# Optimization experiments

Measured on AMD Instinct MI355X. Metric: run time of the kernel, lower is better.

## Reference

```python
"""Hybrid decoder block: parallel differential-attention and chunked spatial-gating branches merged by learned sigmoid gates.

Inputs (float32): x (BATCH, SEQ, D_MODEL) plus per-layer parameters stacked on a leading DEPTH axis.
Output: (BATCH, SEQ, D_MODEL), the final-RMSNormed residual stream.

Per layer:
  h = RMSNorm(x)
  [q, k, v, z_a, u, v_b, z_b, g_a, g_b] = h @ W_in   (one combined input projection)
  branch A: causal differential attention with ALiBi, per-head RMSNorm * (1 - lambda_init), times SiLU(z_a)
  branch B: gMLP spatial gating over causal 128-position chunks, GELU(u) * (W_s LN(GELU(v_b)) + b), times SiLU(z_b)
  merged = sigmoid(g_a) * (A @ W_a) + sigmoid(g_b) * (B @ W_b)
  x = x + merged @ W_out
Finally, y = RMSNorm(x).
"""
import jax, jax.numpy as jnp
from jax import lax
import numpy as np

D_MODEL = 1024
BATCH = 4
SEQ = 4096
DEPTH = 1

N_HEADS_A = 8
HEAD_DIM_A = 64
V_DIM_A = 2 * HEAD_DIM_A
QK_WIDTH_A = N_HEADS_A * 2 * HEAD_DIM_A
WIDTH_A = N_HEADS_A * V_DIM_A
Q_BLOCK = 128
CHUNK = 128
N_GROUPS_B = 8
GROUP_DIM_B = 128
WIDTH_B = N_GROUPS_B * GROUP_DIM_B
SECTION_SIZES = (QK_WIDTH_A, QK_WIDTH_A, WIDTH_A, WIDTH_A, WIDTH_B, WIDTH_B, WIDTH_B, D_MODEL, D_MODEL)
IN_WIDTH = 3 * QK_WIDTH_A + WIDTH_A + 3 * WIDTH_B + 2 * D_MODEL
EPS = 1e-6
SUBLN_EPS = 1e-5
NEG_INF = -1e30


def rms_norm(x, g, eps=EPS):
    xf = x.astype(jnp.float32)
    y = xf * lax.rsqrt(jnp.mean(xf * xf, axis=-1, keepdims=True) + eps)
    return (y * g.astype(jnp.float32)).astype(x.dtype)


def layer_norm(x, g, b, eps=EPS):
    xf = x.astype(jnp.float32)
    mu = jnp.mean(xf, axis=-1, keepdims=True)
    var = jnp.mean(jnp.square(xf - mu), axis=-1, keepdims=True)
    y = (xf - mu) * lax.rsqrt(var + eps)
    return (y * g.astype(jnp.float32) + b.astype(jnp.float32)).astype(x.dtype)


def alibi_slopes(n_heads):
    return 2.0 ** (-8.0 * jnp.arange(1, n_heads + 1, dtype=jnp.float32) / n_heads)


def diff_attention(q, k, v, lam, slopes):
    B, S, H, _, dh = q.shape
    nb = S // Q_BLOCK
    scale = HEAD_DIM_A ** -0.5
    q_blocks = q.reshape(B, nb, Q_BLOCK, H, 2, dh).transpose(1, 0, 2, 3, 4, 5)
    k_pos = jnp.arange(S)

    def one_block(args):
        qi, i = args
        q_pos = i * Q_BLOCK + jnp.arange(Q_BLOCK)
        dist_i = q_pos[:, None] - k_pos[None, :]
        causal = dist_i >= 0
        s = jnp.einsum('bqhmd,bkhmd->bhmqk', qi, k,
                       preferred_element_type=jnp.float32) * scale
        s = s - slopes[None, :, None, None, None] * dist_i.astype(jnp.float32)
        s = jnp.where(causal, s, NEG_INF)
        p = jax.nn.softmax(s, axis=-1)
        a = p[:, :, 0] - lam * p[:, :, 1]
        return jnp.einsum('bhqk,bkhe->bqhe', a.astype(v.dtype), v)

    o = lax.map(one_block, (q_blocks, jnp.arange(nb)))
    return o.transpose(1, 0, 2, 3, 4).reshape(B, S, H, v.shape[-1])


def spatial_gating(u, vb, ln_g, ln_b, w_s, b_s):
    B, S, _ = u.shape
    nc = S // CHUNK
    vn = layer_norm(vb, ln_g, ln_b)
    vr = vn.reshape(B, nc, CHUNK, N_GROUPS_B, GROUP_DIM_B)
    tri = jnp.tril(jnp.ones((CHUNK, CHUNK), dtype=w_s.dtype))
    w_causal = w_s * tri[None]
    mixed = jnp.einsum('gts,bcsgd->bctgd', w_causal, vr) + b_s.T[None, None, :, :, None]
    return u * mixed.reshape(B, S, WIDTH_B)


def setup_inputs(seed: int = 0) -> dict:
    key = jax.random.key(seed)
    ks = jax.random.split(key, 20)
    f32 = jnp.float32
    nrm = lambda k, shp, s: jax.random.normal(k, shp, f32) * s
    return {
        "x": jax.random.normal(ks[0], (BATCH, SEQ, D_MODEL), f32),
        "norm_g": 1.0 + nrm(ks[1], (DEPTH, D_MODEL), 0.02),
        "w_in": nrm(ks[2], (DEPTH, D_MODEL, IN_WIDTH), D_MODEL ** -0.5),
        "lam_q1": nrm(ks[3], (DEPTH, HEAD_DIM_A), 0.1),
        "lam_k1": nrm(ks[4], (DEPTH, HEAD_DIM_A), 0.1),
        "lam_q2": nrm(ks[5], (DEPTH, HEAD_DIM_A), 0.1),
        "lam_k2": nrm(ks[6], (DEPTH, HEAD_DIM_A), 0.1),
        "subln_g": 1.0 + nrm(ks[7], (DEPTH, V_DIM_A), 0.02),
        "ln_b_g": 1.0 + nrm(ks[8], (DEPTH, WIDTH_B), 0.02),
        "ln_b_b": nrm(ks[9], (DEPTH, WIDTH_B), 0.02),
        "w_s": nrm(ks[10], (DEPTH, N_GROUPS_B, CHUNK, CHUNK), CHUNK ** -0.5),
        "b_s": 1.0 + nrm(ks[11], (DEPTH, N_GROUPS_B, CHUNK), 0.02),
        "w_a": nrm(ks[12], (DEPTH, WIDTH_A, D_MODEL), WIDTH_A ** -0.5),
        "w_b": nrm(ks[13], (DEPTH, WIDTH_B, D_MODEL), WIDTH_B ** -0.5),
        "w_out": nrm(ks[14], (DEPTH, D_MODEL, D_MODEL), D_MODEL ** -0.5),
        "final_g": 1.0 + nrm(ks[15], (D_MODEL,), 0.02),
    }


def reference(x, norm_g, w_in, lam_q1, lam_k1, lam_q2, lam_k2, subln_g, ln_b_g, ln_b_b,
              w_s, b_s, w_a, w_b, w_out, final_g):
    B, S, D = x.shape
    slopes = alibi_slopes(N_HEADS_A)
    split_idx = [int(i) for i in np.cumsum(SECTION_SIZES)[:-1]]
    for l in range(DEPTH):
        h = rms_norm(x, norm_g[l])
        proj = jnp.einsum('bsd,dc->bsc', h, w_in[l])
        q, k, v, z_a, u, vb, z_b, g_a, g_b = jnp.split(proj, split_idx, axis=-1)

        lam_init = 0.8 - 0.6 * np.exp(-0.3 * l)
        lam = (jnp.exp(jnp.sum(lam_q1[l].astype(jnp.float32) * lam_k1[l].astype(jnp.float32)))
               - jnp.exp(jnp.sum(lam_q2[l].astype(jnp.float32) * lam_k2[l].astype(jnp.float32)))
               + lam_init)
        qh = q.reshape(B, S, N_HEADS_A, 2, HEAD_DIM_A)
        kh = k.reshape(B, S, N_HEADS_A, 2, HEAD_DIM_A)
        vh = v.reshape(B, S, N_HEADS_A, V_DIM_A)
        o = diff_attention(qh, kh, vh, lam, slopes)
        o = rms_norm(o, subln_g[l], SUBLN_EPS) * (1.0 - lam_init)
        y_a = o.reshape(B, S, WIDTH_A) * jax.nn.silu(z_a)

        y_b = spatial_gating(jax.nn.gelu(u), jax.nn.gelu(vb), ln_b_g[l], ln_b_b[l],
                             w_s[l], b_s[l]) * jax.nn.silu(z_b)

        merged = (jax.nn.sigmoid(g_a) * jnp.einsum('bsc,cd->bsd', y_a, w_a[l])
                  + jax.nn.sigmoid(g_b) * jnp.einsum('bsc,cd->bsd', y_b, w_b[l]))
        x = x + jnp.einsum('bsd,de->bse', merged, w_out[l])
    return rms_norm(x, final_g)
```

## Files before the change

### kernel.hip

```cpp
#include <hip/hip_runtime.h>
#include <hip/hip_cooperative_groups.h>
#include <cstdio>
#include <cstdint>
#include <cmath>
namespace cg = cooperative_groups;
namespace pg8 {
#define PG8_LAS __attribute__((address_space(3)))
typedef unsigned short bf16_t;
typedef short bf16x8 __attribute__((ext_vector_type(8)));
typedef float f32x4 __attribute__((ext_vector_type(4)));
typedef unsigned u32x4 __attribute__((ext_vector_type(4)));
constexpr int BM = 256, BK = 64, HALF = 128, HTB = HALF * BK * 2  , STAGE_BYTES = 8 * HTB, NXCD = 8, WGM = 8;

__host__ __device__ __forceinline__ int lds_byte(int r, int c) { const int st = (r >> 4) * 2 + (c >> 5), rr = r & 15, cc = c & 31, ob = rr * 64 + cc * 2; return st * 1024 + (ob ^ (((ob >> 9) & 1) << 5)); }
__host__ __device__ __forceinline__ void stage_rc(int b, int& R, int& C) { const int st = b / 1024, sb = b % 1024, swz = sb ^ (((sb >> 9) & 1) << 5); R = (st >> 1) * 16 + swz / 64; C = (st & 1) * 32 + (swz % 64) / 2; }
__host__ __device__ __forceinline__ int perm32(int rho) { const int n = rho >> 4, i = rho & 15; return 8 * (i >> 2) + 4 * n + (i & 3); }

struct Unit { int pm, pn; };
struct Gemm { const bf16_t* A; const bf16_t* Bt; int M, N, K; };

struct StaticOrder {
    int nM, nN, nwg, G, c;
    __host__ __device__ void init(int M, int N, int G_, int c_) { nM = M / BM; nN = N / BM; nwg = nM * nN; G = G_; c = c_; }
    __host__ __device__ bool next(int i, Unit& u) const {
// ... 48 lines not shown
    const char* cA = (const char*)g.A + (size_t)cur.pm * tstep; const char* cB = (const char*)g.Bt + (size_t)cur.pn * tstep;
    S.a_ready(cur);
    if constexpr (SP2) {
        PG8_STAGE(PG8_SB(0, 0), cB, voffB); PG8_STAGE(PG8_SB(0, 1), cB + hstep, voffB); PG8_STAGE(PG8_SA(0, 0), cA, voffA); PG8_STAGE(PG8_SA(0, 1), cA + hstep, voffA);
        if (wr == 1) PG8_BAR;
        PG8_WAIT_V(2); PG8_BAR;
        PG8_STAGE(PG8_SB(1, 0), cB + kstep, voffB); PG8_STAGE(PG8_SA(1, 0), cA + kstep, voffA); PG8_STAGE(PG8_SB(1, 1), cB + hstep + kstep, voffB);
        PG8_WAIT_V(6); PG8_BAR;
    } else {
        PG8_STAGE(PG8_SB(0, 0), cB, voffB); PG8_STAGE(PG8_SA(0, 0), cA, voffA); PG8_STAGE(PG8_SB(0, 1), cB + hstep, voffB); PG8_STAGE(PG8_SA(0, 1), cA + hstep, voffA);
        if (wr == 1) PG8_BAR;
        PG8_WAIT_V(4); PG8_BAR;
        PG8_STAGE(PG8_SB(1, 0), cB + kstep, voffB); PG8_STAGE(PG8_SA(1, 0), cA + kstep, voffA); PG8_STAGE(PG8_SB(1, 1), cB + hstep + kstep, voffB);
        PG8_WAIT_V(6); PG8_BAR;
    }
    for (;;) {
        const bool has_next = S.next(ui + 1, nxt);
        const char* nA = has_next ? (const char*)g.A + (size_t)nxt.pm * tstep : cA; const char* nB = has_next ? (const char*)g.Bt + (size_t)nxt.pn * tstep : cB;
        for (int t = 0; t < nt; t += 2) {
            const bool last = (t == nt - 2);
            const char* a1 = cA + (size_t)(t + 1) * kstep;
            const char* a2 = last ? nA : cA + (size_t)(t + 2) * kstep; const char* b2 = last ? nB : cB + (size_t)(t + 2) * kstep;
            const char* a3 = a2 + kstep; const char* b3 = b2 + kstep;
            if (last && has_next) S.a_ready(nxt);
            if constexpr (SP2) {
            PG8_LDB(B0, 0, 0); PG8_LDB(B1, 0, 1); PG8_SCHED; PG8_LDA(At, 0, 0); PG8_STAGE(PG8_SA(1, 1), a1 + hstep, voffA);
            PG8_WAIT_V(8); PG8_WAIT_L(0); PG8_BAR; PG8_MMA(0, 0, At, B0); PG8_MMA(0, 1, At, B1); PG8_BAR; PG8_SCHED;
            PG8_LDA(At, 0, 1); PG8_STAGE(PG8_SB(0, 0), b2, voffB); PG8_STAGE(PG8_SB(0, 1), b2 + hstep, voffB); PG8_STAGE(PG8_SA(0, 0), a2, voffA);
            PG8_WAIT_V(8); PG8_WAIT_L(0); PG8_BAR; PG8_MMA(1, 0, At, B0); PG8_MMA(1, 1, At, B1); PG8_BAR; PG8_SCHED;
            PG8_LDB(B0, 1, 0); PG8_LDB(B1, 1, 1); PG8_SCHED; PG8_LDA(At, 1, 0); PG8_STAGE(PG8_SA(0, 1), a2 + hstep, voffA);
            PG8_WAIT_V(8); PG8_WAIT_L(0); PG8_BAR; PG8_MMA(0, 0, At, B0); PG8_MMA(0, 1, At, B1); PG8_BAR; PG8_SCHED;
            PG8_LDA(At, 1, 1); PG8_STAGE(PG8_SB(1, 0), b3, voffB); PG8_STAGE(PG8_SB(1, 1), b3 + hstep, voffB); PG8_STAGE(PG8_SA(1, 0), a3, voffA);
            PG8_WAIT_V(8); PG8_WAIT_L(0); PG8_BAR; PG8_MMA(1, 0, At, B0); PG8_MMA(1, 1, At, B1); PG8_BAR; PG8_SCHED;
            } else {
            PG8_LDB(B0, 0, 0); PG8_SCHED; PG8_LDA(At, 0, 0); PG8_STAGE(PG8_SA(1, 1), a1 + hstep, voffA);
            PG8_WAIT_L(8); PG8_BAR; PG8_WAIT_L(0); PG8_MMA(0, 0, At, B0); PG8_BAR; PG8_SCHED;
            PG8_LDB(B1, 0, 1); PG8_STAGE(PG8_SB(0, 0), b2, voffB);
            PG8_BAR; PG8_WAIT_L(0); PG8_MMA(0, 1, At, B1); PG8_BAR;
            PG8_LDA(At, 0, 1); PG8_STAGE(PG8_SA(0, 0), a2, voffA);
            PG8_BAR; PG8_WAIT_L(0); PG8_MMA(1, 0, At, B0); PG8_BAR; PG8_SCHED;
            PG8_STAGE(PG8_SB(0, 1), b2 + hstep, voffB);
            PG8_WAIT_V(6); PG8_BAR; PG8_MMA(1, 1, At, B1); PG8_BAR;
            PG8_LDB(B0, 1, 0); PG8_SCHED; PG8_LDA(At, 1, 0); PG8_STAGE(PG8_SA(0, 1), a2 + hstep, voffA);
            PG8_WAIT_L(8); PG8_BAR; PG8_WAIT_L(0); PG8_MMA(0, 0, At, B0); PG8_BAR; PG8_SCHED;
            PG8_LDB(B1, 1, 1); PG8_STAGE(PG8_SB(1, 0), b3, voffB);
            PG8_BAR; PG8_WAIT_L(0); PG8_MMA(0, 1, At, B1); PG8_BAR;
            PG8_LDA(At, 1, 1); PG8_STAGE(PG8_SA(1, 0), a3, voffA);
            PG8_BAR; PG8_WAIT_L(0); PG8_MMA(1, 0, At, B0); PG8_BAR; PG8_SCHED;
            PG8_STAGE(PG8_SB(1, 1), b3 + hstep, voffB);
            PG8_WAIT_V(6); PG8_BAR; PG8_MMA(1, 1, At, B1); PG8_BAR;
            }
        }
        if constexpr (ALIGN_EPI) { if (wr == 0) PG8_BAR; }
        if constexpr (!Epi::AFTER_DRAIN) { E(acc, cur, wr, wc, fr, fq); S.done(cur); }
        if (!has_next) break;
#pragma unroll
        for (int a = 0; a < 2; ++a)
#pragma unroll
            for (int b = 0; b < 2; ++b)
#pragma unroll
                for (int m = 0; m < 4; ++m)
#pragma unroll
                    for (int n = 0; n < 2; ++n) acc[a][b][m][n] = (f32x4){0.f, 0.f, 0.f, 0.f};
        cur = nxt; cA = nA; cB = nB; ++ui;
        if constexpr (ALIGN_EPI) { if (wr == 1) PG8_BAR; }
    }
    PG8_WAIT_V(0);
    if constexpr (!ALIGN_EPI) { if (wr == 0) PG8_BAR; }
    PG8_BAR;
    if constexpr (Epi::AFTER_DRAIN) { E.fused(acc, cur, wr, wc, fr, fq, lds, wid, lane); S.done(cur); }
#undef PG8_SA
#undef PG8_SB
#undef PG8_STAGE
#undef PG8_LDA
#undef PG8_LDB
#undef PG8_MMA
#undef PG8_WAIT_V
#undef PG8_WAIT_L
#undef PG8_BAR
#undef PG8_SCHED
}
}

#ifndef MK_N_LAUNCHES
#define MK_N_LAUNCHES 1
#endif
#ifndef PROBE_SEQ
#define PROBE_SEQ 0, 1, 2, 3, 4, 5
#endif
constexpr int NB = 4, SEQ = 4096, DM = 1024, M = NB * SEQ, NIN = 9216;
constexpr int NWAVES = 8, NTHREADS = 512, N_PHASES = 6;
constexpr size_t MiB = 1u << 20;
constexpr size_t WS_CTL = 0, WS_WS = 1 * MiB, WS_PART = 2 * MiB, WS_PART2 = 4 * MiB, WS_WTA = 6 * MiB, WS_WTB = 8 * MiB, WS_WTO = 10 * MiB,
                 WS_WTIN = 12 * MiB, WS_H = 32 * MiB, WS_Q = 64 * MiB, WS_K = 96 * MiB, WS_V = 128 * MiB, WS_ZA = 160 * MiB, WS_UZ = 192 * MiB,
                 WS_GV = 224 * MiB, WS_END = 256 * MiB;
constexpr int RING_BYTES = 131072, LDS_BYTES = 147456, LDSCTL_OFF = RING_BYTES, MISC_OFF = LDSCTL_OFF + 320;
constexpr size_t CTL_ZERO_BYTES = 65536, CW_BAR = 4096, WS_LAM = 65536;
constexpr float QSCALE = 0.125f * 1.4426950408889634f;
constexpr float LOG2E = 1.4426950408889634f;

#define LAS __attribute__((address_space(3)))
typedef unsigned short bf16;
typedef unsigned v4u __attribute__((ext_vector_type(4)));
typedef unsigned v2u __attribute__((ext_vector_type(2)));
typedef float f32x4 __attribute__((ext_vector_type(4)));
typedef float f32x2 __attribute__((ext_vector_type(2)));
typedef float f32x16 __attribute__((ext_vector_type(16)));
typedef short bf16x8 __attribute__((ext_vector_type(8)));
typedef short s16x4 __attribute__((ext_vector_type(4)));
typedef __bf16 bf16x2_t __attribute__((ext_vector_type(2)));

__device__ __forceinline__ unsigned pk2(float lo, float hi) { f32x2 v = {lo, hi}; bf16x2_t b = __builtin_convertvector(v, bf16x2_t); return __builtin_bit_cast(unsigned, b); }
__device__ __forceinline__ float bflo(unsigned u) { return __uint_as_float(u << 16); }
__device__ __forceinline__ float bfhi(unsigned u) { return __uint_as_float(u & 0xffff0000u); }
__device__ __forceinline__ float fast_sigmoid(float x) { return __builtin_amdgcn_rcpf(1.f + __builtin_amdgcn_exp2f(-LOG2E * x)); }
__device__ __forceinline__ float silu_f(float x) { return x * fast_sigmoid(x); }
__device__ __forceinline__ float gelu_tanh_f(float x) { return x * fast_sigmoid(1.5957691216057308f * (x + 0.044715f * x * x * x)); }
__device__ __forceinline__ float wave_sum(float v) {
#pragma unroll
    for (int o = 1; o < 64; o <<= 1) v += __shfl_xor(v, o);
    return v;
}
__device__ __forceinline__ int crow(int r, int hi) { return (r & 3) + 8 * (r >> 2) + 4 * hi; }

struct EpiInProj {
    static constexpr bool PERM = true, AFTER_DRAIN = false;
    bf16 *Q, *K, *V, *ZA, *UZ, *GV, *GA, *GB; float* part;
    template <int ACT> __device__ __forceinline__ void plain(const pg8::f32x4 (&acc)[2][2][4][2], bf16* base, int row0, int col0, int pn, int wc, int fq) const {
#pragma unroll
        for (int ai = 0; ai < 2; ++ai)
#pragma unroll
            for (int m = 0; m < 4; ++m) {
                const int row = row0 + ai * 128 + m * 16; bf16* rowp = base + (size_t)row * DM + col0;
                float s1 = 0.f, s2 = 0.f;
#pragma unroll
                for (int bj = 0; bj < 2; ++bj) {
                    float v[8];
#pragma unroll
                    for (int j = 0; j < 4; ++j) { v[j] = acc[ai][bj][m][0][j]; v[4 + j] = acc[ai][bj][m][1][j]; }
#pragma unroll
                    for (int j = 0; j < 8; ++j) {
                        if (ACT == 1) v[j] *= QSCALE;
                        if (ACT == 2) v[j] = silu_f(v[j]);
                        if (ACT == 3) { v[j] = gelu_tanh_f(v[j]); s1 += v[j]; s2 += v[j] * v[j]; }
                        if (ACT == 4) v[j] = fast_sigmoid(v[j]);
                    }
                    v4u w; w.x = pk2(v[0], v[1]); w.y = pk2(v[2], v[3]); w.z = pk2(v[4], v[5]); w.w = pk2(v[6], v[7]);
                    *(v4u*)(rowp + bj * 128) = w;
                }
                if (ACT == 3) {
                    s1 += __shfl_xor(s1, 16); s1 += __shfl_xor(s1, 32); s2 += __shfl_xor(s2, 16); s2 += __shfl_xor(s2, 32);
                    if (fq == 0) *(f32x2*)(part + ((size_t)row * 16 + (pn - 24) * 4 + wc) * 2) = (f32x2){s1, s2};
                }
            }
    }
    __device__ __forceinline__ void operator()(const pg8::f32x4 (&acc)[2][2][4][2], const pg8::Unit& u, int wr, int wc, int fr, int fq) const {
        const int pn = u.pn, row0 = u.pm * 256 + wr * 64 + fr, cw = wc * 32 + 8 * fq;
        if (pn >= 16 && pn < 24) {
            const int j = pn - 16;
#pragma unroll
            for (int ai = 0; ai < 2; ++ai)
#pragma unroll
                for (int m = 0; m < 4; ++m) {
                    const int row = row0 + ai * 128 + m * 16; float v[8];
#pragma unroll
                    for (int n = 0; n < 2; ++n)
#pragma unroll
                        for (int e = 0; e < 4; ++e) v[4 * n + e] = gelu_tanh_f(acc[ai][0][m][n][e]) * silu_f(acc[ai][1][m][n][e]);
                    v4u w; w.x = pk2(v[0], v[1]); w.y = pk2(v[2], v[3]); w.z = pk2(v[4], v[5]); w.w = pk2(v[6], v[7]);
                    *(v4u*)(UZ + (size_t)row * DM + j * 128 + cw) = w;
                }
            return;
        }
        const int sec = pn >> 2, col0 = (pn & 3) * 256 + cw;
        if (sec == 0) plain<1>(acc, Q, row0, col0, pn, wc, fq);
        else if (sec == 1) plain<0>(acc, K, row0, col0, pn, wc, fq);
        else if (sec == 2) plain<0>(acc, V, row0, col0, pn, wc, fq);
        else if (sec == 3) plain<2>(acc, ZA, row0, col0, pn, wc, fq);
        else if (sec == 6) plain<3>(acc, GV, row0, col0, pn, wc, fq);
        else if (sec == 7) plain<4>(acc, GA, row0, col0, pn, wc, fq);
        else plain<4>(acc, GB, row0, col0, pn, wc, fq);
    }
};
struct EpiMerge1 {
    static constexpr bool PERM = true, AFTER_DRAIN = false;
    const bf16* G; float* T;
    __device__ __forceinline__ void operator()(const pg8::f32x4 (&acc)[2][2][4][2], const pg8::Unit& u, int wr, int wc, int fr, int fq) const {
        const int row0 = u.pm * 256 + wr * 64 + fr, col0 = u.pn * 256 + wc * 32 + 8 * fq;
#pragma unroll
        for (int ai = 0; ai < 2; ++ai)
#pragma unroll
            for (int m = 0; m < 4; ++m)
#pragma unroll
                for (int bj = 0; bj < 2; ++bj) {
                    const size_t off = (size_t)(row0 + ai * 128 + m * 16) * DM + col0 + bj * 128;
                    const v4u g = *(const v4u*)(G + off);
                    f32x4 t0 = acc[ai][bj][m][0], t1 = acc[ai][bj][m][1];
                    t0[0] *= bflo(g.x); t0[1] *= bfhi(g.x); t0[2] *= bflo(g.y); t0[3] *= bfhi(g.y);
                    t1[0] *= bflo(g.z); t1[1] *= bfhi(g.z); t1[2] *= bflo(g.w); t1[3] *= bfhi(g.w);
                    *(f32x4*)(T + off) = t0; *(f32x4*)(T + off + 4) = t1;
                }
    }
};
struct EpiMerge2 {
    static constexpr bool PERM = true, AFTER_DRAIN = false;
    const bf16* G; const float* T; bf16* O;
    __device__ __forceinline__ void operator()(const pg8::f32x4 (&acc)[2][2][4][2], const pg8::Unit& u, int wr, int wc, int fr, int fq) const {
        const int row0 = u.pm * 256 + wr * 64 + fr, col0 = u.pn * 256 + wc * 32 + 8 * fq;
#pragma unroll
        for (int ai = 0; ai < 2; ++ai)
#pragma unroll
            for (int m = 0; m < 4; ++m)
#pragma unroll
                for (int bj = 0; bj < 2; ++bj) {
                    const size_t off = (size_t)(row0 + ai * 128 + m * 16) * DM + col0 + bj * 128;
                    const v4u g = *(const v4u*)(G + off);
                    f32x4 t0 = *(const f32x4*)(T + off), t1 = *(const f32x4*)(T + off + 4);
                    const f32x4 a0 = acc[ai][bj][m][0], a1 = acc[ai][bj][m][1];
                    t0[0] += a0[0] * bflo(g.x); t0[1] += a0[1] * bfhi(g.x); t0[2] += a0[2] * bflo(g.y); t0[3] += a0[3] * bfhi(g.y);
                    t1[0] += a1[0] * bflo(g.z); t1[1] += a1[1] * bfhi(g.z); t1[2] += a1[2] * bflo(g.w); t1[3] += a1[3] * bfhi(g.w);
                    v4u w; w.x = pk2(t0[0], t0[1]); w.y = pk2(t0[2], t0[3]); w.z = pk2(t1[0], t1[1]); w.w = pk2(t1[2], t1[3]);
                    *(v4u*)(O + off) = w;
                }
    }
};
struct EpiOut {
    static constexpr bool PERM = false, AFTER_DRAIN = false;
    const float* X; float* O; float* part2;
    __device__ __forceinline__ void operator()(const pg8::f32x4 (&acc)[2][2][4][2], const pg8::Unit& u, int wr, int wc, int fr, int fq) const {
        const int row0 = u.pm * 256 + wr * 64 + fr, col0 = u.pn * 256 + wc * 32 + 4 * fq;
#pragma unroll
        for (int ai = 0; ai < 2; ++ai)
#pragma unroll
            for (int m = 0; m < 4; ++m) {
                const int row = row0 + ai * 128 + m * 16; float s2 = 0.f;
#pragma unroll
                for (int bj = 0; bj < 2; ++bj)
#pragma unroll
                    for (int n = 0; n < 2; ++n) {
                        const size_t off = (size_t)row * DM + col0 + bj * 128 + n * 16;
                        const f32x4 v = *(const f32x4*)(X + off) + acc[ai][bj][m][n];
                        s2 += (v[0] * v[0] + v[1] * v[1]) + (v[2] * v[2] + v[3] * v[3]);
                        *(f32x4*)(O + off) = v;
                    }
                s2 += __shfl_xor(s2, 16); s2 += __shfl_xor(s2, 32);
                if (fq == 0) part2[(size_t)row * 16 + u.pn * 4 + wc] = s2;
            }
    }
};

__device__ __forceinline__ int win_src_col(int n) {
    const int pn = n >> 8, cc = n & 255;
    if (pn < 16) return n;
    if (pn < 24) { const int j = pn - 16; return cc < 128 ? 4096 + 128 * j + cc : 6144 + 128 * j + (cc - 128); }
    if (pn < 28) return 5120 + (n - 24 * 256);
    return 7168 + (n - 28 * 256);
}
__device__ __forceinline__ void p0_transpose_item(const float* W, int K, int N, bf16* WT, bool permute, LAS float* scr, int item, int lane) {
    const int nblk = N / 32, kb = item / nblk, nb = item % nblk, k0 = 64 * kb, n0 = 32 * nb;
    const int n0s = permute ? win_src_col(n0) : n0;
#pragma unroll 8
    for (int i = 0; i < 32; ++i) { const int kk = 2 * i + (lane >> 5); scr[kk * 33 + (lane & 31)] = W[(size_t)(k0 + kk) * N + n0s + (lane & 31)]; }
    asm volatile("s_waitcnt lgkmcnt(0)" ::: "memory");
    const int c = lane & 7;
#pragma unroll
    for (int j = 0; j < 4; ++j) { const int n = (lane >> 3) + 8 * j; const LAS float* s = scr + (8 * c) * 33 + n;
        v4u o; o.x = pk2(s[0 * 33], s[1 * 33]); o.y = pk2(s[2 * 33], s[3 * 33]); o.z = pk2(s[4 * 33], s[5 * 33]); o.w = pk2(s[6 * 33], s[7 * 33]);
        *(v4u*)(WT + (size_t)(n0 + n) * K + k0 + 8 * c) = o; }
    asm volatile("s_waitcnt lgkmcnt(0)" ::: "memory");
}

struct Args { const float* in[16]; float* out; unsigned char* ws; int ph_lo, ph_hi; };

__device__ __forceinline__ void p0_prologue(const Args& a, LAS unsigned char* lds, int vcu, int G, int wave, int lane) {
    unsigned char* ws = a.ws;
    LAS float* scr = (LAS float*)(lds + wave * 16384);
    const int gw = vcu * NWAVES + wave, NGW = G * NWAVES;
    constexpr int I_IN = (DM / 64) * (NIN / 32), I_SQ = (DM / 64) * (DM / 32);
    constexpr int NITEMS = I_IN + 3 * I_SQ;
    for (int it = gw; it < NITEMS; it += NGW) {
// ... 27 lines not shown
namespace att {
constexpr int L_K = 0, L_V = 16384, L_WSF = 49152, L_ST = 53248, L_END = L_ST + 65536;
__device__ __forceinline__ s16x4 vtr(const LAS unsigned char* p) { typedef short v4i16_t __attribute__((ext_vector_type(4))); return __builtin_bit_cast(s16x4, __builtin_amdgcn_ds_read_tr16_b64_v4i16((LAS v4i16_t*)p)); }
#define MFMA32(a, b, c) __builtin_amdgcn_mfma_f32_32x32x16_bf16((a), (b), (c), 0, 0, 0)

#define SBAR() __builtin_amdgcn_sched_barrier(0)
#define CINIT16(P, S, C) asm volatile( \
    "v_mov_b32 %0, %17\n\tv_add_f32 %1, %16, %17\n\tv_fmamk_f32 %2, %16, 0x40000000, %17\n\tv_fmamk_f32 %3, %16, 0x40400000, %17\n\t" \
    "v_fmamk_f32 %4, %16, 0x41000000, %17\n\tv_fmamk_f32 %5, %16, 0x41100000, %17\n\tv_fmamk_f32 %6, %16, 0x41200000, %17\n\tv_fmamk_f32 %7, %16, 0x41300000, %17\n\t" \
    "v_fmamk_f32 %8, %16, 0x41800000, %17\n\tv_fmamk_f32 %9, %16, 0x41880000, %17\n\tv_fmamk_f32 %10, %16, 0x41900000, %17\n\tv_fmamk_f32 %11, %16, 0x41980000, %17\n\t" \
    "v_fmamk_f32 %12, %16, 0x41c00000, %17\n\tv_fmamk_f32 %13, %16, 0x41c80000, %17\n\tv_fmamk_f32 %14, %16, 0x41d00000, %17\n\tv_fmamk_f32 %15, %16, 0x41d80000, %17\n\ts_nop 1" \
    : "=&v"(P[0]), "=&v"(P[1]), "=&v"(P[2]), "=&v"(P[3]), "=&v"(P[4]), "=&v"(P[5]), "=&v"(P[6]), "=&v"(P[7]), \
      "=&v"(P[8]), "=&v"(P[9]), "=&v"(P[10]), "=&v"(P[11]), "=&v"(P[12]), "=&v"(P[13]), "=&v"(P[14]), "=&v"(P[15]) \
    : "v"(S), "v"(C))
__device__ __forceinline__ void glds16(const void* gsrc, unsigned lds_dst) { unsigned keep;
    asm volatile("s_mov_b32 %0, m0\n\ts_mov_b32 m0, %2\n\ts_nop 0\n\tglobal_load_lds_dwordx4 %1, off\n\ts_mov_b32 m0, %0" : "=&s"(keep) : "v"(gsrc), "s"(lds_dst) : "memory"); }
#define MX3(a, b, c) __builtin_fmaxf(__builtin_fmaxf((a), (b)), (c))
__device__ __forceinline__ void sweep(f32x16 (&o)[4], const bf16* Qm, const bf16* Km, const bf16* Vh, int q0, int NT, float sl, LAS unsigned char* lds, int tid, int wid, int lane, int r32, int hi) {
    const int q0w = q0 + wid * 32, qrow = q0w + r32;
    bf16x8 qr[4];
#pragma unroll
    for (int d0 = 0; d0 < 4; ++d0) qr[d0] = *(const bf16x8*)(Qm + (size_t)qrow * DM + d0 * 16 + hi * 8);
#pragma unroll
    for (int e = 0; e < 4; ++e)
#pragma unroll
        for (int i = 0; i < 16; ++i) o[e][i] = 0.f;
    float mhat = 0.f, lsum = 0.f;
    LAS float* wsf = (LAS float*)(lds + L_WSF) + wid * 64;
    const unsigned koff = (unsigned)(lane * DM + wid * 8);
    const unsigned voff0 = (unsigned)((16 * (wid & 3) + (lane >> 2)) * DM + (wid >> 2) * 32 + (lane & 3) * 8), voff1 = voff0 + 64;
#define ATT_STAGE(tt, bb) do { const bf16* Kt_ = Km + (size_t)(tt) * 64 * DM; const bf16* Vt_ = Vh + (size_t)(tt) * 64 * DM; \
        glds16(Kt_ + koff, ldsb + L_K + (bb) * 8192 + wid * 1024); glds16(Vt_ + voff0, ldsb + L_V + (bb) * 16384 + wid * 1024); glds16(Vt_ + voff1, ldsb + L_V + (bb) * 16384 + 8192 + wid * 1024); } while (0)
    const unsigned ldsb = (unsigned)(uintptr_t)lds;
    ATT_STAGE(0, 0);
    asm volatile("s_waitcnt vmcnt(0)" ::: "memory");
    __syncthreads();
    const int voff = ((lane >> 4) & 1) * 32 + (lane & 3) * 8 + (4 * hi + ((lane & 15) >> 2)) * 64;
    for (int t = 0; t < NT; ++t) {
        const int buf = t & 1;
        if (t + 1 < NT) ATT_STAGE(t + 1, buf ^ 1);
        if (64 * t <= q0w + 31) {
            const LAS unsigned char* Kb = lds + L_K + buf * 8192 + hi * 1024 + r32 * 16;
            const LAS unsigned char* Vb = lds + L_V + buf * 16384 + voff;
            bf16x8 kf[8];
#pragma unroll
            for (int d0 = 0; d0 < 4; ++d0) { kf[2 * d0] = *(const LAS bf16x8*)(Kb + d0 * 2048); kf[2 * d0 + 1] = *(const LAS bf16x8*)(Kb + d0 * 2048 + 512); }
            const float cb0 = sl * (float)(64 * t + 4 * hi - q0w) - mhat, cb1 = cb0 + 32.f * sl;
            f32x16 p0, p1;
            CINIT16(p0, sl, cb0); CINIT16(p1, sl, cb1);
            SBAR();
#pragma unroll
            for (int d0 = 0; d0 < 4; ++d0) { p0 = MFMA32(kf[2 * d0], qr[d0], p0); p1 = MFMA32(kf[2 * d0 + 1], qr[d0], p1); }
            s16x4 vl[2][4], vh[2][4];
#pragma unroll
            for (int e = 0; e < 2; ++e)
#pragma unroll
                for (int s = 0; s < 4; ++s) { vl[e][s] = vtr(Vb + e * 4096 + s * 1024); vh[e][s] = vtr(Vb + e * 4096 + s * 1024 + 512); }
            SBAR();
            if (64 * t + 63 > q0w) {
                const int lim = qrow - 64 * t - 4 * hi;
#pragma unroll
                for (int i = 0; i < 16; ++i) { const int n_i = (i & 3) + 8 * (i >> 2); if (n_i > lim) p0[i] = -INFINITY; if (n_i + 32 > lim) p1[i] = -INFINITY; }
            }
            float ra = MX3(p0[0], p0[1], p1[0]), rb = MX3(p0[2], p0[3], p1[1]); ra = MX3(ra, p1[2], p1[3]);
#pragma unroll
            for (int i = 4; i < 16; i += 4) { ra = MX3(ra, p0[i], p0[i + 1]); rb = MX3(rb, p0[i + 2], p0[i + 3]); ra = MX3(ra, p1[i], p1[i + 1]); rb = MX3(rb, p1[i + 2], p1[i + 3]); }
            float rm = __builtin_fmaxf(ra, rb);
            { auto rr = __builtin_amdgcn_permlane32_swap(__float_as_uint(rm), __float_as_uint(rm), false, false); rm = __builtin_fmaxf(__uint_as_float(rr[0]), __uint_as_float(rr[1])); }
            if (t == 0 || __any(rm > 8.f)) {
                const float dl = (t == 0) ? rm : __builtin_fmaxf(rm, 0.f); mhat += dl;
#pragma unroll
                for (int i = 0; i < 16; ++i) { p0[i] -= dl; p1[i] -= dl; }
                if (t != 0) {
                    const float f = __builtin_amdgcn_exp2f(-dl); lsum *= f;
                    if (hi == 0) wsf[r32] = f;
                    asm volatile("s_waitcnt lgkmcnt(0)" ::: "memory");
#pragma unroll
                    for (int i = 0; i < 16; ++i) { const float fi = wsf[crow(i, hi)];
#pragma unroll
                        for (int e = 0; e < 4; ++e) o[e][i] *= fi; }
                }
            }
            float ls0 = 0.f, ls1 = 0.f;
#pragma unroll
            for (int i = 0; i < 16; ++i) { p0[i] = __builtin_amdgcn_exp2f(p0[i]); p1[i] = __builtin_amdgcn_exp2f(p1[i]); ls0 += p0[i]; ls1 += p1[i]; }
            lsum += ls0 + ls1;
            bf16x8 pa[4];
            { v4u w;
              w.x = pk2(p0[0], p0[1]); w.y = pk2(p0[2], p0[3]); w.z = pk2(p0[4], p0[5]); w.w = pk2(p0[6], p0[7]); pa[0] = __builtin_bit_cast(bf16x8, w);
              w.x = pk2(p0[8], p0[9]); w.y = pk2(p0[10], p0[11]); w.z = pk2(p0[12], p0[13]); w.w = pk2(p0[14], p0[15]); pa[1] = __builtin_bit_cast(bf16x8, w);
              w.x = pk2(p1[0], p1[1]); w.y = pk2(p1[2], p1[3]); w.z = pk2(p1[4], p1[5]); w.w = pk2(p1[6], p1[7]); pa[2] = __builtin_bit_cast(bf16x8, w);
              w.x = pk2(p1[8], p1[9]); w.y = pk2(p1[10], p1[11]); w.z = pk2(p1[12], p1[13]); w.w = pk2(p1[14], p1[15]); pa[3] = __builtin_bit_cast(bf16x8, w); }
            SBAR();
#define PV_E(E, X) do { _Pragma("unroll") for (int s = 0; s < 4; ++s) o[E] = MFMA32(pa[s], __builtin_shufflevector(vl[X][s], vh[X][s], 0, 1, 2, 3, 4, 5, 6, 7), o[E]); } while (0)
#define RD_E(E, X) do { _Pragma("unroll") for (int s = 0; s < 4; ++s) { vl[X][s] = vtr(Vb + (E) * 4096 + s * 1024); vh[X][s] = vtr(Vb + (E) * 4096 + s * 1024 + 512); } } while (0)
            PV_E(0, 0); SBAR();
            RD_E(2, 0); PV_E(1, 1); SBAR();
            RD_E(3, 1); PV_E(2, 0); SBAR();
            PV_E(3, 1);
#undef PV_E
#undef RD_E
        }
        asm volatile("s_waitcnt vmcnt(0)" ::: "memory");
        __syncthreads();
    }
    { auto rr = __builtin_amdgcn_permlane32_swap(__float_as_uint(lsum), __float_as_uint(lsum), false, false); lsum = __uint_as_float(rr[0]) + __uint_as_float(rr[1]); }
    if (hi == 0) wsf[32 + r32] = lsum;
    asm volatile("s_waitcnt lgkmcnt(0)" ::: "memory");
#pragma unroll
    for (int i = 0; i < 16; ++i) { const float rl = __builtin_amdgcn_rcpf(wsf[32 + crow(i, hi)]);
#pragma unroll
        for (int e = 0; e < 4; ++e) o[e][i] *= rl; }
    asm volatile("s_waitcnt lgkmcnt(0)" ::: "memory");
}

__device__ __forceinline__ void unit(int b, int h, int qb, bf16* Q, const bf16* K, const bf16* V, const bf16* ZA, const float* subg, float lam, LAS unsigned char* lds, bool dry = false) {
    const int tid = threadIdx.x, lane = tid & 63, r32 = lane & 31, hi = lane >> 5, wid = __builtin_amdgcn_readfirstlane(tid >> 6);
    const size_t rowbase = (size_t)b * SEQ; const int q0 = qb * 256, NT = 4 * (qb + 1);
    const float sl = exp2f(-(float)(h + 1)) * LOG2E;
    f32x16 o[4];
    LAS unsigned* stw = (LAS unsigned*)(lds + L_ST) + wid * 2048 + lane;
    sweep(o, Q + rowbase * DM + h * 128, K + rowbase * DM + h * 128, V + rowbase * DM + h * 128, q0, NT, sl, lds, tid, wid, lane, r32, hi);
#pragma unroll
    for (int e = 0; e < 4; ++e)
#pragma unroll
        for (int i = 0; i < 8; ++i) stw[(e * 8 + i) * 64] = pk2(o[e][2 * i], o[e][2 * i + 1]);
    sweep(o, Q + rowbase * DM + h * 128 + 64, K + rowbase * DM + h * 128 + 64, V + rowbase * DM + h * 128, q0, NT, sl, lds, tid, wid, lane, r32, hi);
    float ssq[16];
#pragma unroll
    for (int e = 0; e < 4; ++e)
#pragma unroll
        for (int i = 0; i < 8; ++i) { const unsigned w = stw[(e * 8 + i) * 64];
            o[e][2 * i] = bflo(w) - lam * o[e][2 * i]; o[e][2 * i + 1] = bfhi(w) - lam * o[e][2 * i + 1]; }
#pragma unroll
    for (int i = 0; i < 16; ++i) { float s = 0.f;
#pragma unroll
        for (int e = 0; e < 4; ++e) s += o[e][i] * o[e][i];
#pragma unroll
        for (int x = 1; x < 32; x <<= 1) s += __shfl_xor(s, x);
        ssq[i] = 0.8f / sqrtf(s * (1.f / 128.f) + 1e-5f); }
    asm volatile("s_waitcnt lgkmcnt(0)" ::: "memory");
    LAS bf16* stg = (LAS bf16*)(lds + L_ST) + wid * 4096;
#pragma unroll
    for (int e = 0; e < 4; ++e) { const float gs = subg[32 * e + r32];
#pragma unroll
        for (int i = 0; i < 16; ++i) stg[crow(i, hi) * 128 + 32 * e + r32] = (bf16)(pk2(o[e][i] * ssq[i] * gs, 0.f) & 0xffffu); }
    asm volatile("s_waitcnt lgkmcnt(0)" ::: "memory");
    bf16* Y = Q;
#pragma unroll
    for (int it = 0; it < 8; ++it) {
        const int row = it * 4 + (lane >> 4), ch = lane & 15;
        const size_t off = (rowbase + q0 + wid * 32 + row) * DM + h * 128 + ch * 8;
        const v4u yv = *(const LAS v4u*)(stg + row * 128 + ch * 8), zv = *(const v4u*)(ZA + off);
        v4u w;
// ... 132 lines not shown
            asm volatile("s_waitcnt vmcnt(0)" ::: "memory");
        }
    }
    __syncthreads();
}

__global__ void __launch_bounds__(NTHREADS, 2) fwd_kernel(Args args) {
    extern __shared__ __attribute__((aligned(16))) unsigned char lds_raw[];
    LAS unsigned char* lds = (LAS unsigned char*)lds_raw;
    cg::grid_group grid = cg::this_grid();
    const int tid = threadIdx.x, lane = tid & 63, wave = __builtin_amdgcn_readfirstlane(tid >> 6);
    const int G = gridDim.x, bx = blockIdx.x, vcu = (G % 8 == 0) ? (bx % 8) * (G / 8) + bx / 8 : bx;
    unsigned char* ws = args.ws;
    const int lo = args.ph_lo, hi_ph = args.ph_hi;
#define IN(k) (lo <= (k) && (k) < hi_ph)
    for (int u = tid; u < (LDS_BYTES - LDSCTL_OFF) / 4; u += NTHREADS) ((LAS unsigned*)(lds + LDSCTL_OFF))[u] = 0u;
    __syncthreads();
    XcdBarrier bar = xcd_barrier_post((unsigned*)(ws + WS_CTL) + CW_BAR, (volatile LAS unsigned*)(lds + MISC_OFF) + 8);
    if (args.ph_hi > 1000) grid.sync();
#define SEAM(k) do { if (IN(k) && IN((k) + 1)) xcd_barrier(bar); } while (0)
    bf16 *Hb = (bf16*)(ws + WS_H), *Qb = (bf16*)(ws + WS_Q), *Kb = (bf16*)(ws + WS_K), *Vb = (bf16*)(ws + WS_V), *ZAb = (bf16*)(ws + WS_ZA), *UZb = (bf16*)(ws + WS_UZ), *GVb = (bf16*)(ws + WS_GV);
    bf16 *GAb = (bf16*)args.out, *GBb = (bf16*)args.out + (size_t)M * DM;
    float* part = (float*)(ws + WS_PART); float* part2 = (float*)(ws + WS_PART2);

    if (IN(0)) { p0_prologue(args, lds, vcu, G, wave, lane); }
    SEAM(0);
    if (IN(1)) {
        pg8::Gemm g{Hb, (const bf16*)(ws + WS_WTIN), M, NIN, DM}; pg8::StaticOrder S; S.init(M, NIN, G, bx);
        EpiInProj E{Qb, Kb, Vb, ZAb, UZb, GVb, GAb, GBb, part};
        pg8::gemm_phase<EpiInProj, pg8::StaticOrder, true, true>(lds, g, S, E);
    }
    SEAM(1);
    if (IN(2)) {
        const float lam = ((const float*)(ws + WS_LAM))[0];
        for (int pi = vcu; pi < 256; pi += G) {
            const int bh = pi >> 3, s = pi & 7;
#ifndef NO_ATT
            att::unit(bh >> 3, bh & 7, 15 - s, Qb, Kb, Vb, ZAb, args.in[7], lam, lds);
            att::unit(bh >> 3, bh & 7, s, Qb, Kb, Vb, ZAb, args.in[7], lam, lds);
#endif
        }
        for (int u = vcu; u < 1024; u += G) gm::unit(u >> 3, u & 7, UZb, GVb, part, (const bf16*)(ws + WS_WS), args.in[8], args.in[9], args.in[11], lds);
    }
    if (IN(6)) {
        const float lam = ((const float*)(ws + WS_LAM))[0];
        for (int pi = vcu; pi < 256; pi += G) { const int bh = pi >> 3, s = pi & 7;
            att::unit(bh >> 3, bh & 7, 15 - s, Qb, Kb, Vb, ZAb, args.in[7], lam, lds, true); att::unit(bh >> 3, bh & 7, s, Qb, Kb, Vb, ZAb, args.in[7], lam, lds, true); }
    }
    if (IN(7)) {
        for (int u = vcu; u < 1024; u += G) gm::unit(u >> 3, u & 7, UZb, GVb, part, (const bf16*)(ws + WS_WS), args.in[8], args.in[9], args.in[11], lds, true);
    }
    SEAM(2);
    if (IN(3)) {
        float* T = (float*)(ws + WS_K);
        { pg8::Gemm g{Qb, (const bf16*)(ws + WS_WTA), M, DM, DM}; pg8::StaticOrder S; S.init(M, DM, G, bx); EpiMerge1 E{GAb, T};
          pg8::gemm_phase<EpiMerge1, pg8::StaticOrder, true, true>(lds, g, S, E); }
        __syncthreads();
        { pg8::Gemm g{UZb, (const bf16*)(ws + WS_WTB), M, DM, DM}; pg8::StaticOrder S; S.init(M, DM, G, bx); EpiMerge2 E{GBb, T, Hb};
          pg8::gemm_phase<EpiMerge2, pg8::StaticOrder, true, true>(lds, g, S, E); }
    }
    SEAM(3);
    if (IN(4)) {
        pg8::Gemm g{Hb, (const bf16*)(ws + WS_WTO), M, DM, DM}; pg8::StaticOrder S; S.init(M, DM, G, bx); EpiOut E{args.in[0], args.out, part2};
        pg8::gemm_phase<EpiOut, pg8::StaticOrder, true, true>(lds, g, S, E);
    }
    SEAM(4);
    if (IN(5)) {
        const int gw = vcu * NWAVES + wave, NGW = G * NWAVES; const float* fg = args.in[15];
        f32x4 g4[4];
#pragma unroll
        for (int j = 0; j < 4; ++j) g4[j] = ((const f32x4*)fg)[64 * j + lane];
        for (int m = gw; m < M; m += NGW) {
            float s = (lane < 16) ? part2[(size_t)m * 16 + lane] : 0.f;
            s = wave_sum(s);
            const float rstd = 1.0f / sqrtf(s * (1.f / DM) + 1e-6f);
            f32x4* xr = (f32x4*)(args.out + (size_t)m * DM) + lane;
#pragma unroll
            for (int j = 0; j < 4; ++j) xr[64 * j] = xr[64 * j] * rstd * g4[j];
        }
    }
#undef IN
#undef SEAM
}

extern "C" void kernel_launch(void* const* d_in, const int* in_sizes, int n_in, void* d_out, int out_size, void* d_ws, size_t ws_size, hipStream_t stream) {
    static int grid = 0;
    if (grid == 0) {
        if (n_in != 16 || out_size != M * DM || ws_size < WS_END) { fprintf(stderr, "kernel_launch: unexpected shapes (n_in %d out %d ws %zu)\n", n_in, out_size, ws_size); grid = -1; return; }
        int dev = 0, cus = 0, per_cu = 0;
        hipGetDevice(&dev); hipDeviceGetAttribute(&cus, hipDeviceAttributeMultiprocessorCount, dev);
        hipFuncSetAttribute((const void*)fwd_kernel, hipFuncAttributeMaxDynamicSharedMemorySize, LDS_BYTES);
        hipOccupancyMaxActiveBlocksPerMultiprocessor(&per_cu, (const void*)fwd_kernel, NTHREADS, LDS_BYTES);
        if (per_cu < 1) per_cu = 1;
        grid = cus * per_cu;
        (void)hipGetLastError();
    }
    if (grid < 0) return;
    (void)hipMemsetAsync((char*)d_ws + WS_CTL, 0, CTL_ZERO_BYTES, stream);
    Args a{};
    for (int i = 0; i < 16; ++i) a.in[i] = (const float*)d_in[i];
    a.out = (float*)d_out; a.ws = (unsigned char*)d_ws;
#if MK_N_LAUNCHES == 1
    a.ph_lo = 0; a.ph_hi = N_PHASES;
    void* kargs[] = {&a};
    hipError_t e = hipLaunchCooperativeKernel((const void*)fwd_kernel, dim3(grid), dim3(NTHREADS), kargs, LDS_BYTES, stream);
    if (e != hipSuccess) fprintf(stderr, "cooperative launch failed: %s (grid %d)\n", hipGetErrorString(e), grid);
#else
    { const int seq[] = {PROBE_SEQ};
      for (int i = 0; i < (int)(sizeof(seq) / sizeof(int)); ++i) { a.ph_lo = seq[i]; a.ph_hi = seq[i] + 1; hipLaunchKernelGGL(fwd_kernel, dim3(grid), dim3(NTHREADS), LDS_BYTES, stream, a); } }
#endif
}
```

Measured before the change: 859.3 us.

## Chain merge GEMMs in one accumulator and software-pipeline attention PV loop

The two merge GEMMs (y_a@W_a and y_b@W_b) are fused into one phase. Paired units keep the accumulator live, prescaling it by sig(g_a)/sig(g_b), then add the second GEMM and scale by sig(g_b). This removes the fp32 temporary round trip through global memory and a barrier. The attention P·V step is also reordered to interleave exp/pack with MFMA and V reads, using sched_group_barrier hints. The catch: dividing by the sigmoid gate adds reciprocal work and may lose precision when sig(g_b) is small.

```diff
diff --git a/kernel.hip b/kernel.hip
--- a/kernel.hip
+++ b/kernel.hip
@@ -124,8 +124,11 @@
             }
         }
         if constexpr (ALIGN_EPI) { if (wr == 0) PG8_BAR; }
+        bool keep_acc = false;
+        if constexpr (Epi::CHAIN) { if (cur.pm < Epi::CHAIN_PM) { E.mid(acc, cur, wr, wc, fr, fq); keep_acc = true; } else { E(acc, cur, wr, wc, fr, fq); } S.done(cur); } else
         if constexpr (!Epi::AFTER_DRAIN) { E(acc, cur, wr, wc, fr, fq); S.done(cur); }
         if (!has_next) break;
+        if (!keep_acc)
 #pragma unroll
         for (int a = 0; a < 2; ++a)
 #pragma unroll
@@ -196,7 +199,7 @@
 __device__ __forceinline__ int crow(int r, int hi) { return (r & 3) + 8 * (r >> 2) + 4 * hi; }
 
 struct EpiInProj {
-    static constexpr bool PERM = true, AFTER_DRAIN = false;
+    static constexpr bool PERM = true, AFTER_DRAIN = false, CHAIN = false;
     bf16 *Q, *K, *V, *ZA, *UZ, *GV, *GA, *GB; float* part;
     template <int ACT> __device__ __forceinline__ void plain(const pg8::f32x4 (&acc)[2][2][4][2], bf16* base, int row0, int col0, int pn, int wc, int fq) const {
 #pragma unroll
@@ -254,10 +257,10 @@
         else plain<4>(acc, GB, row0, col0, pn, wc, fq);
     }
 };
-struct EpiMerge1 {
-    static constexpr bool PERM = true, AFTER_DRAIN = false;
-    const bf16* G; float* T;
-    __device__ __forceinline__ void operator()(const pg8::f32x4 (&acc)[2][2][4][2], const pg8::Unit& u, int wr, int wc, int fr, int fq) const {
+struct EpiMergeChain {
+    static constexpr bool PERM = true, AFTER_DRAIN = false, CHAIN = true; static constexpr int CHAIN_PM = 256;
+    const bf16 *GA, *GB; bf16* O;
+    __device__ __forceinline__ void mid(pg8::f32x4 (&acc)[2][2][4][2], const pg8::Unit& u, int wr, int wc, int fr, int fq) const {
         const int row0 = u.pm * 256 + wr * 64 + fr, col0 = u.pn * 256 + wc * 32 + 8 * fq;
 #pragma unroll
         for (int ai = 0; ai < 2; ++ai)
@@ -266,19 +269,16 @@
 #pragma unroll
                 for (int bj = 0; bj < 2; ++bj) {
                     const size_t off = (size_t)(row0 + ai * 128 + m * 16) * DM + col0 + bj * 128;
-                    const v4u g = *(const v4u*)(G + off);
-                    f32x4 t0 = acc[ai][bj][m][0], t1 = acc[ai][bj][m][1];
-                    t0[0] *= bflo(g.x); t0[1] *= bfhi(g.x); t0[2] *= bflo(g.y); t0[3] *= bfhi(g.y);
-                    t1[0] *= bflo(g.z); t1[1] *= bfhi(g.z); t1[2] *= bflo(g.w); t1[3] *= bfhi(g.w);
-                    *(f32x4*)(T + off) = t0; *(f32x4*)(T + off + 4) = t1;
+                    const v4u a = *(const v4u*)(GA + off), b = *(const v4u*)(GB + off);
+                    pg8::f32x4& t0 = acc[ai][bj][m][0]; pg8::f32x4& t1 = acc[ai][bj][m][1];
+                    t0[0] *= bflo(a.x) * __builtin_amdgcn_rcpf(bflo(b.x)); t0[1] *= bfhi(a.x) * __builtin_amdgcn_rcpf(bfhi(b.x));
+                    t0[2] *= bflo(a.y) * __builtin_amdgcn_rcpf(bflo(b.y)); t0[3] *= bfhi(a.y) * __builtin_amdgcn_rcpf(bfhi(b.y));
+                    t1[0] *= bflo(a.z) * __builtin_amdgcn_rcpf(bflo(b.z)); t1[1] *= bfhi(a.z) * __builtin_amdgcn_rcpf(bfhi(b.z));
+                    t1[2] *= bflo(a.w) * __builtin_amdgcn_rcpf(bflo(b.w)); t1[3] *= bfhi(a.w) * __builtin_amdgcn_rcpf(bfhi(b.w));
                 }
     }
-};
-struct EpiMerge2 {
-    static constexpr bool PERM = true, AFTER_DRAIN = false;
-    const bf16* G; const float* T; bf16* O;
     __device__ __forceinline__ void operator()(const pg8::f32x4 (&acc)[2][2][4][2], const pg8::Unit& u, int wr, int wc, int fr, int fq) const {
-        const int row0 = u.pm * 256 + wr * 64 + fr, col0 = u.pn * 256 + wc * 32 + 8 * fq;
+        const int row0 = (u.pm - 256) * 256 + wr * 64 + fr, col0 = (u.pn - 4) * 256 + wc * 32 + 8 * fq;
 #pragma unroll
         for (int ai = 0; ai < 2; ++ai)
 #pragma unroll
@@ -286,18 +286,23 @@
 #pragma unroll
                 for (int bj = 0; bj < 2; ++bj) {
                     const size_t off = (size_t)(row0 + ai * 128 + m * 16) * DM + col0 + bj * 128;
-                    const v4u g = *(const v4u*)(G + off);
-                    f32x4 t0 = *(const f32x4*)(T + off), t1 = *(const f32x4*)(T + off + 4);
-                    const f32x4 a0 = acc[ai][bj][m][0], a1 = acc[ai][bj][m][1];
-                    t0[0] += a0[0] * bflo(g.x); t0[1] += a0[1] * bfhi(g.x); t0[2] += a0[2] * bflo(g.y); t0[3] += a0[3] * bfhi(g.y);
-                    t1[0] += a1[0] * bflo(g.z); t1[1] += a1[1] * bfhi(g.z); t1[2] += a1[2] * bflo(g.w); t1[3] += a1[3] * bfhi(g.w);
-                    v4u w; w.x = pk2(t0[0], t0[1]); w.y = pk2(t0[2], t0[3]); w.z = pk2(t1[0], t1[1]); w.w = pk2(t1[2], t1[3]);
+                    const v4u g = *(const v4u*)(GB + off);
+                    const pg8::f32x4 a0 = acc[ai][bj][m][0], a1 = acc[ai][bj][m][1];
+                    v4u w; w.x = pk2(a0[0] * bflo(g.x), a0[1] * bfhi(g.x)); w.y = pk2(a0[2] * bflo(g.y), a0[3] * bfhi(g.y));
+                    w.z = pk2(a1[0] * bflo(g.z), a1[1] * bfhi(g.z)); w.w = pk2(a1[2] * bflo(g.w), a1[3] * bfhi(g.w));
                     *(v4u*)(O + off) = w;
                 }
     }
 };
+struct MergeOrder {
+    pg8::StaticOrder base;
+    __device__ void init(int G, int c) { base.init(M, DM, G, c); }
+    __device__ bool next(int i, pg8::Unit& u) const { pg8::Unit b; if (!base.next(i >> 1, b)) return false; u.pm = b.pm + ((i & 1) ? 256 : 0); u.pn = b.pn + ((i & 1) ? 4 : 0); return true; }
+    __device__ __forceinline__ void a_ready(const pg8::Unit&) const {}
+    __device__ __forceinline__ void done(const pg8::Unit&) const {}
+};
 struct EpiOut {
-    static constexpr bool PERM = false, AFTER_DRAIN = false;
+    static constexpr bool PERM = false, AFTER_DRAIN = false, CHAIN = false;
     const float* X; float* O; float* part2;
     __device__ __forceinline__ void operator()(const pg8::f32x4 (&acc)[2][2][4][2], const pg8::Unit& u, int wr, int wc, int fr, int fq) const {
         const int row0 = u.pm * 256 + wr * 64 + fr, col0 = u.pn * 256 + wc * 32 + 4 * fq;
@@ -431,10 +436,13 @@
 #pragma unroll
             for (int d0 = 0; d0 < 4; ++d0) { p0 = MFMA32(kf[2 * d0], qr[d0], p0); p1 = MFMA32(kf[2 * d0 + 1], qr[d0], p1); }
             s16x4 vl[2][4], vh[2][4];
-#pragma unroll
-            for (int e = 0; e < 2; ++e)
-#pragma unroll
-                for (int s = 0; s < 4; ++s) { vl[e][s] = vtr(Vb + e * 4096 + s * 1024); vh[e][s] = vtr(Vb + e * 4096 + s * 1024 + 512); }
+#define RD_S(S, X) do { _Pragma("unroll") for (int e = 0; e < 4; ++e) { vl[X][e] = vtr(Vb + e * 4096 + (S) * 1024); vh[X][e] = vtr(Vb + e * 4096 + (S) * 1024 + 512); } } while (0)
+#define PV_S(PA, X) do { _Pragma("unroll") for (int e = 0; e < 4; ++e) o[e] = MFMA32(PA, __builtin_shufflevector(vl[X][e], vh[X][e], 0, 1, 2, 3, 4, 5, 6, 7), o[e]); } while (0)
+#define EXP8(P, B, PA) do { _Pragma("unroll") for (int j = 0; j < 8; ++j) { P[(B) + j] = __builtin_amdgcn_exp2f(P[(B) + j]); } \
+        lsa += (P[(B)] + P[(B) + 1]) + (P[(B) + 2] + P[(B) + 3]); lsb += (P[(B) + 4] + P[(B) + 5]) + (P[(B) + 6] + P[(B) + 7]); \
+        v4u w_; w_.x = pk2(P[(B)], P[(B) + 1]); w_.y = pk2(P[(B) + 2], P[(B) + 3]); w_.z = pk2(P[(B) + 4], P[(B) + 5]); w_.w = pk2(P[(B) + 6], P[(B) + 7]); PA = __builtin_bit_cast(bf16x8, w_); } while (0)
+#define GAPS4() do { _Pragma("unroll") for (int g_ = 0; g_ < 4; ++g_) { __builtin_amdgcn_sched_group_barrier(0x008, 1, 0); __builtin_amdgcn_sched_group_barrier(0x002, 6, 0); __builtin_amdgcn_sched_group_barrier(0x100, 2, 0); } } while (0)
+            RD_S(0, 0); RD_S(1, 1);
             SBAR();
             if (64 * t + 63 > q0w) {
                 const int lim = qrow - 64 * t - 4 * hi;
@@ -460,25 +468,17 @@
                         for (int e = 0; e < 4; ++e) o[e][i] *= fi; }
                 }
             }
-            float ls0 = 0.f, ls1 = 0.f;
-#pragma unroll
-            for (int i = 0; i < 16; ++i) { p0[i] = __builtin_amdgcn_exp2f(p0[i]); p1[i] = __builtin_amdgcn_exp2f(p1[i]); ls0 += p0[i]; ls1 += p1[i]; }
-            lsum += ls0 + ls1;
-            bf16x8 pa[4];
-            { v4u w;
-              w.x = pk2(p0[0], p0[1]); w.y = pk2(p0[2], p0[3]); w.z = pk2(p0[4], p0[5]); w.w = pk2(p0[6], p0[7]); pa[0] = __builtin_bit_cast(bf16x8, w);
-              w.x = pk2(p0[8], p0[9]); w.y = pk2(p0[10], p0[11]); w.z = pk2(p0[12], p0[13]); w.w = pk2(p0[14], p0[15]); pa[1] = __builtin_bit_cast(bf16x8, w);
-              w.x = pk2(p1[0], p1[1]); w.y = pk2(p1[2], p1[3]); w.z = pk2(p1[4], p1[5]); w.w = pk2(p1[6], p1[7]); pa[2] = __builtin_bit_cast(bf16x8, w);
-              w.x = pk2(p1[8], p1[9]); w.y = pk2(p1[10], p1[11]); w.z = pk2(p1[12], p1[13]); w.w = pk2(p1[14], p1[15]); pa[3] = __builtin_bit_cast(bf16x8, w); }
-            SBAR();
-#define PV_E(E, X) do { _Pragma("unroll") for (int s = 0; s < 4; ++s) o[E] = MFMA32(pa[s], __builtin_shufflevector(vl[X][s], vh[X][s], 0, 1, 2, 3, 4, 5, 6, 7), o[E]); } while (0)
-#define RD_E(E, X) do { _Pragma("unroll") for (int s = 0; s < 4; ++s) { vl[X][s] = vtr(Vb + (E) * 4096 + s * 1024); vh[X][s] = vtr(Vb + (E) * 4096 + s * 1024 + 512); } } while (0)
-            PV_E(0, 0); SBAR();
-            RD_E(2, 0); PV_E(1, 1); SBAR();
-            RD_E(3, 1); PV_E(2, 0); SBAR();
-            PV_E(3, 1);
-#undef PV_E
-#undef RD_E
+            float lsa = 0.f, lsb = 0.f; bf16x8 pa0, pa1, pa2, pa3;
+            EXP8(p0, 0, pa0); SBAR();
+            EXP8(p0, 8, pa1); PV_S(pa0, 0); RD_S(2, 0); GAPS4(); SBAR();
+            EXP8(p1, 0, pa2); PV_S(pa1, 1); RD_S(3, 1); GAPS4(); SBAR();
+            EXP8(p1, 8, pa3); PV_S(pa2, 0); GAPS4(); SBAR();
+            PV_S(pa3, 1);
+            lsum += lsa + lsb;
+#undef RD_S
+#undef PV_S
+#undef EXP8
+#undef GAPS4
         }
         asm volatile("s_waitcnt vmcnt(0)" ::: "memory");
         __syncthreads();
@@ -717,12 +717,9 @@
     }
     SEAM(2);
     if (IN(3)) {
-        float* T = (float*)(ws + WS_K);
-        { pg8::Gemm g{Qb, (const bf16*)(ws + WS_WTA), M, DM, DM}; pg8::StaticOrder S; S.init(M, DM, G, bx); EpiMerge1 E{GAb, T};
-          pg8::gemm_phase<EpiMerge1, pg8::StaticOrder, true, true>(lds, g, S, E); }
-        __syncthreads();
-        { pg8::Gemm g{UZb, (const bf16*)(ws + WS_WTB), M, DM, DM}; pg8::StaticOrder S; S.init(M, DM, G, bx); EpiMerge2 E{GBb, T, Hb};
-          pg8::gemm_phase<EpiMerge2, pg8::StaticOrder, true, true>(lds, g, S, E); }
+        static_assert(WS_UZ - WS_Q == (size_t)256 * 256 * DM * 2 && WS_WTB - WS_WTA == (size_t)4 * 256 * DM * 2, "chained merge units address y_b / W_b^T as tile offsets of y_a / W_a^T");
+        pg8::Gemm g{Qb, (const bf16*)(ws + WS_WTA), M, DM, DM}; MergeOrder S; S.init(G, bx); EpiMergeChain E{GAb, GBb, Hb};
+        pg8::gemm_phase<EpiMergeChain, MergeOrder, true, true>(lds, g, S, E);
     }
     SEAM(3);
     if (IN(4)) {
```

Result: faster. 823.2 us (-4.2%).
